# Performance work log

Measured on AMD Instinct MI355X. Metric: run time of the kernel, lower is better.

Reference implementation:

```python
"""One post-norm DeepNorm hybrid decoder layer with two parallel causal convolutional token mixers.

Token-mixing sublayer (parallel branches, Griffin-style gated merge):
  p = x @ w_in                      one combined input projection, columns split into
      [B_a | C_a | v_a | val_b | gate_b | g_a | g_b]
  mixer A (short gated conv): y_a = w_out_a( B_a * conv3_causal( C_a * v_a ) )
  mixer B (Conformer conv module): y_b = w_out_b( swish( LN_c( conv31_causal( GLU(val_b, gate_b) ) ) ) )
  merged = sigmoid(g_a) * y_a + sigmoid(g_b) * y_b ;  mix = merged @ w_o
  x1 = LayerNorm(alpha * x + mix)
Channel-mixing sublayer (squared-ReLU MLP):
  x2 = LayerNorm(alpha * x1 + relu(x1 @ w_up)^2 @ w_down)
alpha = (2*DEPTH)^(1/4); output projections initialised scaled by (8*DEPTH)^(-1/4).

Input  x: (BATCH, SEQ, D_MODEL) float32.  Output: (BATCH, SEQ, D_MODEL).
"""
import jax, jax.numpy as jnp
from jax import lax
import numpy as np

D_MODEL = 1024
BATCH = 4
SEQ = 8192
DEPTH = 1

D_A = D_MODEL
D_B = D_MODEL
CONV_A_WIDTH = 3
CONV_B_WIDTH = 31
D_FF = 4 * D_MODEL
LN_EPS = 1e-5
ALPHA = (2.0 * DEPTH) ** 0.25
BETA = (8.0 * DEPTH) ** -0.25
W_IN_COLS = 3 * D_A + 2 * D_B + 2 * D_MODEL


def layernorm(x, gamma, beta):
    xf = x.astype(jnp.float32)
    mu = jnp.mean(xf, axis=-1, keepdims=True)
    var = jnp.mean(jnp.square(xf - mu), axis=-1, keepdims=True)
    y = (xf - mu) * lax.rsqrt(var + LN_EPS)
    y = y * gamma.astype(jnp.float32) + beta.astype(jnp.float32)
    return y.astype(x.dtype)


def causal_depthwise_conv(x, w):
    """x: (B, S, C), w: (K, C). out[t] = sum_k w[k] * x[t - K + 1 + k] (zero for t<0)."""
    k = w.shape[0]
    c = x.shape[-1]
    return lax.conv_general_dilated(
        x, w[:, None, :].astype(x.dtype),
        window_strides=(1,),
        padding=[(k - 1, 0)],
        dimension_numbers=("NWC", "WIO", "NWC"),
        feature_group_count=c,
    )


def setup_inputs(seed: int = 0) -> dict:
    key = jax.random.key(seed)
    ks = jax.random.split(key, 20)
    f32 = jnp.float32
    nrm = lambda k, shape, scale: jax.random.normal(k, shape, f32) * scale
    return {
        "x": jax.random.normal(ks[0], (BATCH, SEQ, D_MODEL), f32),
        "w_in": nrm(ks[1], (D_MODEL, W_IN_COLS), D_MODEL ** -0.5),
        "conv_a_w": nrm(ks[2], (CONV_A_WIDTH, D_A), CONV_A_WIDTH ** -0.5),
        "w_out_a": nrm(ks[3], (D_A, D_MODEL), BETA * D_A ** -0.5),
        "conv_b_w": nrm(ks[4], (CONV_B_WIDTH, D_B), CONV_B_WIDTH ** -0.5),
        "conv_b_bias": nrm(ks[5], (D_B,), 0.02),
        "ln_b_gamma": 1.0 + nrm(ks[6], (D_B,), 0.02),
        "ln_b_beta": nrm(ks[7], (D_B,), 0.02),
        "w_out_b": nrm(ks[8], (D_B, D_MODEL), BETA * D_B ** -0.5),
        "w_o": nrm(ks[9], (D_MODEL, D_MODEL), BETA * D_MODEL ** -0.5),
        "ln1_gamma": 1.0 + nrm(ks[10], (D_MODEL,), 0.02),
        "ln1_beta": nrm(ks[11], (D_MODEL,), 0.02),
        "w_up": nrm(ks[12], (D_MODEL, D_FF), D_MODEL ** -0.5),
        "w_down": nrm(ks[13], (D_FF, D_MODEL), BETA * D_FF ** -0.5),
        "ln2_gamma": 1.0 + nrm(ks[14], (D_MODEL,), 0.02),
        "ln2_beta": nrm(ks[15], (D_MODEL,), 0.02),
    }


def token_mixer(x, w_in, conv_a_w, w_out_a, conv_b_w, conv_b_bias,
                ln_b_gamma, ln_b_beta, w_out_b, w_o):
    p = jnp.einsum("bsd,dc->bsc", x, w_in)
    splits = np.cumsum([D_A, D_A, D_A, D_B, D_B, D_MODEL])
    b_a, c_a, v_a, val_b, gate_b, g_a, g_b = jnp.split(p, splits, axis=-1)

    y_a = b_a * causal_depthwise_conv(c_a * v_a, conv_a_w)
    y_a = jnp.einsum("bsc,cd->bsd", y_a, w_out_a)

    u = val_b * jax.nn.sigmoid(gate_b)
    u = causal_depthwise_conv(u, conv_b_w) + conv_b_bias.astype(u.dtype)
    u = jax.nn.silu(layernorm(u, ln_b_gamma, ln_b_beta))
    y_b = jnp.einsum("bsc,cd->bsd", u, w_out_b)

    merged = jax.nn.sigmoid(g_a) * y_a + jax.nn.sigmoid(g_b) * y_b
    return jnp.einsum("bsd,de->bse", merged, w_o)


def channel_mixer(x, w_up, w_down):
    h = jnp.square(jax.nn.relu(jnp.einsum("bsd,df->bsf", x, w_up)))
    return jnp.einsum("bsf,fd->bsd", h, w_down)


def reference(x, w_in, conv_a_w, w_out_a, conv_b_w, conv_b_bias, ln_b_gamma,
              ln_b_beta, w_out_b, w_o, ln1_gamma, ln1_beta, w_up, w_down,
              ln2_gamma, ln2_beta):
    alpha = jnp.asarray(ALPHA, dtype=x.dtype)
    for _ in range(DEPTH):
        mix = token_mixer(x, w_in, conv_a_w, w_out_a, conv_b_w, conv_b_bias,
                          ln_b_gamma, ln_b_beta, w_out_b, w_o)
        x = layernorm(alpha * x + mix, ln1_gamma, ln1_beta)
        ff = channel_mixer(x, w_up, w_down)
        x = layernorm(alpha * x + ff, ln2_gamma, ln2_beta)
    return x
```

## Files before the change

### kernel.hip

```cpp
#include <hip/hip_runtime.h>
#include <hip/hip_cooperative_groups.h>
#include <cstdio>
#include <cstdint>
namespace cg = cooperative_groups;

namespace pg8 {
#define PG8_LAS __attribute__((address_space(3)))
typedef unsigned short bf16_t;
typedef short bf16x8 __attribute__((ext_vector_type(8)));
typedef float f32x4 __attribute__((ext_vector_type(4)));
typedef float f32x2 __attribute__((ext_vector_type(2)));
typedef unsigned u32x4 __attribute__((ext_vector_type(4)));
constexpr int BM = 256, BK = 64, HALF = 128, HTB = HALF * BK * 2, STAGE_BYTES = 8 * HTB, NXCD = 8, WGM = 8;

__host__ __device__ __forceinline__ int lds_byte(int r, int c) { const int st = (r >> 4) * 2 + (c >> 5), rr = r & 15, cc = c & 31, ob = rr * 64 + cc * 2; return st * 1024 + (ob ^ (((ob >> 9) & 1) << 5)); }
__host__ __device__ __forceinline__ void stage_rc(int b, int& R, int& C) { const int st = b / 1024, sb = b % 1024, swz = sb ^ (((sb >> 9) & 1) << 5); R = (st >> 1) * 16 + swz / 64; C = (st & 1) * 32 + (swz % 64) / 2; }
__host__ __device__ __forceinline__ int perm32(int rho) { const int n = rho >> 4, i = rho & 15; return 8 * (i >> 2) + 4 * n + (i & 3); }

struct Unit { int pm, pn; };
struct Gemm { const bf16_t* A; const bf16_t* Bt; int M, N, K, lda, ldb; };

struct StaticOrder {
    int nM, nN, nwg, G, c;
    __host__ __device__ void init(int M, int N, int G_, int c_) { nM = M / BM; nN = N / BM; nwg = nM * nN; G = G_; c = c_; }
    __host__ __device__ bool next(int i, Unit& u) const {
        const long L = (long)i * G + c; if (L >= nwg) return false;
        int wgid = (int)L; { const int q = nwg / NXCD, r = nwg % NXCD, xcd = wgid % NXCD, off = wgid / NXCD; wgid = (xcd < r ? xcd * (q + 1) : r * (q + 1) + (xcd - r) * q) + off; }
        const int nig = WGM * nN, gid = wgid / nig, fm = gid * WGM, gsz = (nM - fm) < WGM ? (nM - fm) : WGM;
        u.pm = fm + ((wgid % nig) % gsz); u.pn = (wgid % nig) / gsz; return true;
    }
};

__device__ __forceinline__ unsigned cvt_pk_bf16(float lo, float hi) { unsigned r; asm volatile("v_cvt_pk_bf16_f32 %0, %1, %2" : "=v"(r) : "v"(lo), "v"(hi)); return r; }
__device__ __forceinline__ float sigm(float x) { return __builtin_amdgcn_rcpf(1.0f + __builtin_amdgcn_exp2f(-1.4426950408889634f * x)); }
__device__ __forceinline__ f32x4 sigm4(f32x4 v) { return (f32x4){sigm(v[0]), sigm(v[1]), sigm(v[2]), sigm(v[3])}; }
__device__ __forceinline__ u32x4 pack8(f32x4 v0, f32x4 v1) { u32x4 w; w.x = cvt_pk_bf16(v0[0], v0[1]); w.y = cvt_pk_bf16(v0[2], v0[3]); w.z = cvt_pk_bf16(v1[0], v1[1]); w.w = cvt_pk_bf16(v1[2], v1[3]); return w; }
__device__ __forceinline__ void unpack8(u32x4 w, f32x4& v0, f32x4& v1) {
    v0[0] = __uint_as_float(w.x << 16); v0[1] = __uint_as_float(w.x & 0xffff0000u); v0[2] = __uint_as_float(w.y << 16); v0[3] = __uint_as_float(w.y & 0xffff0000u);
    v1[0] = __uint_as_float(w.z << 16); v1[1] = __uint_as_float(w.z & 0xffff0000u); v1[2] = __uint_as_float(w.w << 16); v1[3] = __uint_as_float(w.w & 0xffff0000u);
}

struct EpiP1 {
    static constexpr bool PERM = true, AFTER_DRAIN = false;
    bf16_t* P5; size_t seg; int ldc;
    __device__ __forceinline__ void operator()(const f32x4 (&acc)[2][2][4][2], const Unit& u, int wr, int wc, int fr, int fq) const {
        const int row0 = u.pm * BM + wr * 64 + fr, pn = u.pn;
        if (pn < 4 || pn >= 20) {
            bf16_t* base = P5 + (pn < 4 ? (size_t)0 : (pn < 24 ? 3 * seg : 4 * seg)); const int colt = pn < 4 ? pn * 256 : (pn < 24 ? (pn - 20) * 256 : (pn - 24) * 256); const bool sg = pn >= 20;
            const int col0 = colt + wc * 32 + 8 * fq;
#pragma unroll
            for (int ai = 0; ai < 2; ++ai)
#pragma unroll
                for (int m = 0; m < 4; ++m) { bf16_t* rowp = base + (size_t)(row0 + ai * HALF + m * 16) * ldc + col0;
#pragma unroll
                    for (int bj = 0; bj < 2; ++bj) { f32x4 v0 = acc[ai][bj][m][0], v1 = acc[ai][bj][m][1];
                        if (sg) { v0 = sigm4(v0); v1 = sigm4(v1); }
                        *(u32x4*)(rowp + bj * HALF) = pack8(v0, v1); } }
        } else {
            const bool glu = pn >= 12; bf16_t* base = P5 + (glu ? 2 * seg : seg); const int t = glu ? pn - 12 : pn - 4; const int col0 = t * 128 + wc * 32 + 8 * fq;
#pragma unroll
            for (int ai = 0; ai < 2; ++ai)
#pragma unroll
                for (int m = 0; m < 4; ++m) { bf16_t* rowp = base + (size_t)(row0 + ai * HALF + m * 16) * ldc + col0;
                    f32x4 a0 = acc[ai][0][m][0], a1 = acc[ai][0][m][1], b0 = acc[ai][1][m][0], b1 = acc[ai][1][m][1];
                    if (glu) { b0 = sigm4(b0); b1 = sigm4(b1); }
                    *(u32x4*)rowp = pack8(a0 * b0, a1 * b1); }
        }
    }
};
struct EpiGateA {
    static constexpr bool PERM = true, AFTER_DRAIN = false;
    const bf16_t* SG; float* T; int ldc;
    __device__ __forceinline__ void operator()(const f32x4 (&acc)[2][2][4][2], const Unit& u, int wr, int wc, int fr, int fq) const {
        const int row0 = u.pm * BM + wr * 64 + fr, col0 = u.pn * BM + wc * 32 + 8 * fq;
#pragma unroll
        for (int ai = 0; ai < 2; ++ai)
#pragma unroll
            for (int m = 0; m < 4; ++m) { const size_t off = (size_t)(row0 + ai * HALF + m * 16) * ldc + col0;
#pragma unroll
                for (int bj = 0; bj < 2; ++bj) { f32x4 g0, g1; unpack8(*(const u32x4*)(SG + off + bj * HALF), g0, g1);
                    *(f32x4*)(T + off + bj * HALF) = g0 * acc[ai][bj][m][0]; *(f32x4*)(T + off + bj * HALF + 4) = g1 * acc[ai][bj][m][1]; } }
    }
};
struct EpiGateB {
    static constexpr bool PERM = true, AFTER_DRAIN = false;
    const bf16_t* SG; const float* T; bf16_t* O; int ldc;
    __device__ __forceinline__ void operator()(const f32x4 (&acc)[2][2][4][2], const Unit& u, int wr, int wc, int fr, int fq) const {
        const int row0 = u.pm * BM + wr * 64 + fr, col0 = u.pn * BM + wc * 32 + 8 * fq;
#pragma unroll
        for (int ai = 0; ai < 2; ++ai)
#pragma unroll
            for (int m = 0; m < 4; ++m) { const size_t off = (size_t)(row0 + ai * HALF + m * 16) * ldc + col0;
#pragma unroll
                for (int bj = 0; bj < 2; ++bj) { f32x4 g0, g1; unpack8(*(const u32x4*)(SG + off + bj * HALF), g0, g1);
                    const f32x4 t0 = *(const f32x4*)(T + off + bj * HALF), t1 = *(const f32x4*)(T + off + bj * HALF + 4);
                    *(u32x4*)(O + off + bj * HALF) = pack8(t0 + g0 * acc[ai][bj][m][0], t1 + g1 * acc[ai][bj][m][1]); } }
    }
};
struct EpiRes {
    static constexpr bool PERM = false, AFTER_DRAIN = false;
    const float* base; float* out; int ldc; float alpha;
    __device__ __forceinline__ void operator()(const f32x4 (&acc)[2][2][4][2], const Unit& u, int wr, int wc, int fr, int fq) const {
        const int row0 = u.pm * BM + wr * 64 + fr, col0 = u.pn * BM + wc * 32 + 4 * fq;
#pragma unroll
        for (int ai = 0; ai < 2; ++ai)
#pragma unroll
            for (int m = 0; m < 4; ++m) { const size_t off = (size_t)(row0 + ai * HALF + m * 16) * ldc + col0;
#pragma unroll
                for (int bj = 0; bj < 2; ++bj)
#pragma unroll
                    for (int n = 0; n < 2; ++n) { const f32x4 b = *(const f32x4*)(base + off + bj * HALF + n * 16);
                        *(f32x4*)(out + off + bj * HALF + n * 16) = b * alpha + acc[ai][bj][m][n]; } }
    }
};
struct EpiRelu2 {
    static constexpr bool PERM = true, AFTER_DRAIN = false;
    bf16_t* O; int ldc;
    __device__ __forceinline__ void operator()(const f32x4 (&acc)[2][2][4][2], const Unit& u, int wr, int wc, int fr, int fq) const {
        const int row0 = u.pm * BM + wr * 64 + fr, col0 = u.pn * BM + wc * 32 + 8 * fq;
#pragma unroll
        for (int ai = 0; ai < 2; ++ai)
#pragma unroll
            for (int m = 0; m < 4; ++m) { bf16_t* rowp = O + (size_t)(row0 + ai * HALF + m * 16) * ldc + col0;
#pragma unroll
                for (int bj = 0; bj < 2; ++bj) { f32x4 v0 = acc[ai][bj][m][0], v1 = acc[ai][bj][m][1];
                    v0 = __builtin_elementwise_max(v0, (f32x4){0.f, 0.f, 0.f, 0.f}); v1 = __builtin_elementwise_max(v1, (f32x4){0.f, 0.f, 0.f, 0.f});
                    *(u32x4*)(rowp + bj * HALF) = pack8(v0 * v0, v1 * v1); } }
    }
};

template <class Epi, class Sched, bool ALIGN_EPI>
__device__ __forceinline__ void gemm_phase(PG8_LAS unsigned char* lds, const Gemm g, const Sched& S, const Epi& E) {
    const int tid = threadIdx.x, wid = __builtin_amdgcn_readfirstlane(tid >> 6), lane = tid & 63, wr = wid >> 2, wc = wid & 3, fr = lane & 15, fq = lane >> 4;
    const int K = g.K, nt = K / BK;
    unsigned voffA[2], voffB[2];
#pragma unroll
    for (int i = 0; i < 2; ++i) { int R, C; stage_rc(tid * 16 + i * 8192, R, C); const int Rb = Epi::PERM ? ((R & ~31) + perm32(R & 31)) : R;
        voffA[i] = (unsigned)(R * g.lda + C) * 2u; voffB[i] = (unsigned)(Rb * g.ldb + C) * 2u; }
    const size_t kstep = (size_t)(BK * 2);
    const size_t hstepA = (size_t)HALF * g.lda * 2, hstepB = (size_t)HALF * g.ldb * 2;
    const size_t tstepA = 2 * hstepA, tstepB = 2 * hstepB;
    const unsigned ldsw = (unsigned)wid * 1024u;
    const int aoff = lds_byte(wr * 64 + fr, fq * 8), boff = lds_byte(wc * 32 + fr, fq * 8);
#define PG8_SA(b, h) (((b) * 2 + (h)) * HTB)
#define PG8_SB(b, h) ((4 + (b) * 2 + (h)) * HTB)
#define PG8_STAGE(bufoff, gbase, voff) do { _Pragma("unroll") for (int _i = 0; _i < 2; ++_i) \
        __builtin_amdgcn_global_load_lds((const unsigned*)((const char*)(gbase) + (voff)[_i]), (PG8_LAS unsigned*)(lds + (bufoff) + ldsw + _i * 8192), 16, 0, 0); } while (0)
#define PG8_LDA(dst, b, h) do { _Pragma("unroll") for (int m = 0; m < 4; ++m) _Pragma("unroll") for (int k = 0; k < 2; ++k) dst[m][k] = *(const PG8_LAS bf16x8*)(lds + PG8_SA(b, h) + aoff + m * 2048 + k * 1024); } while (0)
#define PG8_LDB(dst, b, h) do { _Pragma("unroll") for (int n = 0; n < 2; ++n) _Pragma("unroll") for (int k = 0; k < 2; ++k) dst[n][k] = *(const PG8_LAS bf16x8*)(lds + PG8_SB(b, h) + boff + n * 2048 + k * 1024); } while (0)
#define PG8_MMA(ai, bj, At, Bt) do { __builtin_amdgcn_s_setprio(1); _Pragma("unroll") for (int m = 0; m < 4; ++m) _Pragma("unroll") for (int n = 0; n < 2; ++n) _Pragma("unroll") for (int k = 0; k < 2; ++k) \
        acc[ai][bj][m][n] = __builtin_amdgcn_mfma_f32_16x16x32_bf16(Bt[n][k], At[m][k], acc[ai][bj][m][n], 0, 0, 0); __builtin_amdgcn_s_setprio(0); } while (0)
#define PG8_WAIT_V(n) asm volatile("s_waitcnt vmcnt(" #n ")" ::: "memory")
#define PG8_WAIT_L(n) asm volatile("s_waitcnt lgkmcnt(" #n ")" ::: "memory")
#define PG8_BAR __builtin_amdgcn_s_barrier()
#define PG8_SCHED __builtin_amdgcn_sched_barrier(0)
    Unit cur, nxt; int ui = 0;
    if (!S.next(0, cur)) return;
    f32x4 acc[2][2][4][2];
#pragma unroll
    for (int a = 0; a < 2; ++a)
#pragma unroll
        for (int b = 0; b < 2; ++b)
#pragma unroll
            for (int m = 0; m < 4; ++m)
#pragma unroll
                for (int n = 0; n < 2; ++n) acc[a][b][m][n] = (f32x4){0.f, 0.f, 0.f, 0.f};
    bf16x8 At[4][2], B0[2][2], B1[2][2];
    const char* cA = (const char*)g.A + (size_t)cur.pm * tstepA; const char* cB = (const char*)g.Bt + (size_t)cur.pn * tstepB;
    PG8_STAGE(PG8_SB(0, 0), cB, voffB); PG8_STAGE(PG8_SB(0, 1), cB + hstepB, voffB); PG8_STAGE(PG8_SA(0, 0), cA, voffA); PG8_STAGE(PG8_SA(0, 1), cA + hstepA, voffA);
    if (wr == 1) PG8_BAR;
    PG8_WAIT_V(2); PG8_BAR;
    PG8_STAGE(PG8_SB(1, 0), cB + kstep, voffB); PG8_STAGE(PG8_SA(1, 0), cA + kstep, voffA); PG8_STAGE(PG8_SB(1, 1), cB + hstepB + kstep, voffB);
    PG8_WAIT_V(6); PG8_BAR;
    for (;;) {
        const bool has_next = S.next(ui + 1, nxt);
        const char* nA = has_next ? (const char*)g.A + (size_t)nxt.pm * tstepA : cA; const char* nB = has_next ? (const char*)g.Bt + (size_t)nxt.pn * tstepB : cB;
        for (int t = 0; t < nt; t += 2) {
            const bool last = (t == nt - 2);
            const char* a1 = cA + (size_t)(t + 1) * kstep;
            const char* a2 = last ? nA : cA + (size_t)(t + 2) * kstep; const char* b2 = last ? nB : cB + (size_t)(t + 2) * kstep;
            const char* a3 = a2 + kstep; const char* b3 = b2 + kstep;
            PG8_LDB(B0, 0, 0); PG8_LDB(B1, 0, 1); PG8_SCHED; PG8_LDA(At, 0, 0); PG8_STAGE(PG8_SA(1, 1), a1 + hstepA, voffA);
            PG8_WAIT_V(8); PG8_WAIT_L(0); PG8_BAR; PG8_MMA(0, 0, At, B0); PG8_MMA(0, 1, At, B1); PG8_BAR; PG8_SCHED;
            PG8_LDA(At, 0, 1); PG8_STAGE(PG8_SB(0, 0), b2, voffB); PG8_STAGE(PG8_SB(0, 1), b2 + hstepB, voffB); PG8_STAGE(PG8_SA(0, 0), a2, voffA);
            PG8_WAIT_V(8); PG8_WAIT_L(0); PG8_BAR; PG8_MMA(1, 0, At, B0); PG8_MMA(1, 1, At, B1); PG8_BAR; PG8_SCHED;
            PG8_LDB(B0, 1, 0); PG8_LDB(B1, 1, 1); PG8_SCHED; PG8_LDA(At, 1, 0); PG8_STAGE(PG8_SA(0, 1), a2 + hstepA, voffA);
            PG8_WAIT_V(8); PG8_WAIT_L(0); PG8_BAR; PG8_MMA(0, 0, At, B0); PG8_MMA(0, 1, At, B1); PG8_BAR; PG8_SCHED;
            PG8_LDA(At, 1, 1); PG8_STAGE(PG8_SB(1, 0), b3, voffB); PG8_STAGE(PG8_SB(1, 1), b3 + hstepB, voffB); PG8_STAGE(PG8_SA(1, 0), a3, voffA);
            PG8_WAIT_V(8); PG8_WAIT_L(0); PG8_BAR; PG8_MMA(1, 0, At, B0); PG8_MMA(1, 1, At, B1); PG8_BAR; PG8_SCHED;
        }
        if constexpr (ALIGN_EPI) { if (wr == 0) PG8_BAR; }
        E(acc, cur, wr, wc, fr, fq);
        if (!has_next) break;
#pragma unroll
        for (int a = 0; a < 2; ++a)
#pragma unroll
            for (int b = 0; b < 2; ++b)
#pragma unroll
                for (int m = 0; m < 4; ++m)
#pragma unroll
                    for (int n = 0; n < 2; ++n) acc[a][b][m][n] = (f32x4){0.f, 0.f, 0.f, 0.f};
        cur = nxt; cA = nA; cB = nB; ++ui;
        if constexpr (ALIGN_EPI) { if (wr == 1) PG8_BAR; }
    }
    PG8_WAIT_V(0);
    if constexpr (!ALIGN_EPI) { if (wr == 0) PG8_BAR; }
    PG8_BAR;
#undef PG8_SA
#undef PG8_SB
#undef PG8_STAGE
#undef PG8_LDA
#undef PG8_LDB
#undef PG8_MMA
#undef PG8_WAIT_V
#undef PG8_WAIT_L
#undef PG8_BAR
#undef PG8_SCHED
}
}

constexpr int NWAVES = 8;
constexpr int BATCH = 4, SEQ = 8192, D = 1024, FF = 4096, NIN = 7 * D;
constexpr int M = BATCH * SEQ;
constexpr float LN_EPS = 1e-5f;
constexpr float ALPHA = 1.189207115002721f;
constexpr int TT = 32;
constexpr size_t MiB = 1u << 20;
constexpr size_t WS_WIN = 1 * MiB, WS_WAB = 15 * MiB, WS_WO = 19 * MiB, WS_WUP = 21 * MiB, WS_WDN = 29 * MiB;
constexpr size_t WS_XB = 40 * MiB;
constexpr size_t WS_BA = 104 * MiB, WS_CV = 168 * MiB, WS_U0 = 232 * MiB, WS_SGA = 296 * MiB, WS_SGB = 360 * MiB;
constexpr size_t WS_T = 104 * MiB;
constexpr size_t WS_MG = 40 * MiB;
constexpr size_t WS_X1B = 104 * MiB;
constexpr size_t WS_H = 168 * MiB;
constexpr size_t WS_END = 424 * MiB;
constexpr int LDS_BYTES = 147456;

#define GAS __attribute__((address_space(1)))
#define LAS __attribute__((address_space(3)))
typedef unsigned short bf16;
typedef unsigned v4u __attribute__((ext_vector_type(4)));
typedef unsigned v2u __attribute__((ext_vector_type(2)));
typedef float f32x4 __attribute__((ext_vector_type(4)));
typedef float f32x2 __attribute__((ext_vector_type(2)));
#define LDS_WAIT() asm volatile("s_waitcnt lgkmcnt(0)" ::: "memory")
__device__ __forceinline__ unsigned f2bf(float f) { unsigned u = __builtin_bit_cast(unsigned, f); return (u + 0x7fffu + ((u >> 16) & 1u)) >> 16; }
__device__ __forceinline__ unsigned pk2(float lo, float hi) { return f2bf(lo) | (f2bf(hi) << 16); }

struct Frame {
    LAS unsigned char* lds;
    int tid, lane, wave, vcu, G;
    const float *x, *w_in, *conv_a_w, *w_out_a, *conv_b_w, *conv_b_bias, *lnb_g, *lnb_b, *w_out_b, *w_o, *ln1_g, *ln1_b, *w_up, *w_down, *ln2_g, *ln2_b;
    float* out;
    bf16 *WIN, *WAB, *WO, *WUP, *WDN, *XB, *BA, *CV, *U0, *SGA, *SGB, *MG, *X1B, *HB;
    float* T;
};

__device__ __forceinline__ float wave_sum(float v) {
#pragma unroll
    for (int o = 1; o < 64; o <<= 1) v += __shfl_xor(v, o);
    return v;
}
__device__ __forceinline__ void p0_transpose_item(const float* W, int N, bf16* WT, int ldt, int koff, int k0, int n0, int drow0, LAS float* scr, int lane) {
#pragma unroll 8
    for (int i = 0; i < 32; ++i) { const int kk = 2 * i + (lane >> 5); scr[kk * 33 + (lane & 31)] = W[(size_t)(k0 + kk) * N + n0 + (lane & 31)]; }
    LDS_WAIT(); asm volatile("" ::: "memory");
    const int c = lane & 7;
#pragma unroll
    for (int j = 0; j < 4; ++j) { const int n = (lane >> 3) + 8 * j; const LAS float* s = scr + (8 * c) * 33 + n;
        v4u o; o.x = pk2(s[0 * 33], s[1 * 33]); o.y = pk2(s[2 * 33], s[3 * 33]); o.z = pk2(s[4 * 33], s[5 * 33]); o.w = pk2(s[6 * 33], s[7 * 33]);
        *(GAS v4u*)(WT + (size_t)(drow0 + n) * ldt + koff + k0 + 8 * c) = o; }
    LDS_WAIT(); asm volatile("" ::: "memory");
}
__device__ __forceinline__ int win_row(int n0) {
    const int seg = n0 >> 10, j = n0 & 1023;
    if (seg == 0) return j;
    if (seg == 1) return 1024 + (j >> 7) * 256 + (j & 127);
    if (seg == 2) return 1024 + (j >> 7) * 256 + 128 + (j & 127);
    if (seg == 3) return 3072 + (j >> 7) * 256 + (j & 127);
    if (seg == 4) return 3072 + (j >> 7) * 256 + 128 + (j & 127);
    if (seg == 5) return 5120 + j;
    return 6144 + j;
}
__device__ __forceinline__ void p0_prologue(Frame& F) {
    LAS float* scr = (LAS float*)(F.lds + F.wave * 16384);
    const int gw = F.vcu * NWAVES + F.wave, NGW = F.G * NWAVES;
    constexpr int I_IN = (D / 64) * (NIN / 32), I_SQ = (D / 64) * (D / 32), I_UP = (D / 64) * (FF / 32), I_DN = (FF / 64) * (D / 32);
    constexpr int NITEMS = I_IN + 3 * I_SQ + I_UP + I_DN;
    for (int it = gw; it < NITEMS; it += NGW) {
        int r = it;
        if (r < I_IN) { const int nb = NIN / 32, k0 = 64 * (r / nb), n0 = 32 * (r % nb); p0_transpose_item(F.w_in, NIN, F.WIN, D, 0, k0, n0, win_row(n0), scr, F.lane); continue; } r -= I_IN;
        if (r < I_SQ) { const int nb = D / 32, k0 = 64 * (r / nb), n0 = 32 * (r % nb); p0_transpose_item(F.w_out_a, D, F.WAB, 2 * D, 0, k0, n0, n0, scr, F.lane); continue; } r -= I_SQ;
        if (r < I_SQ) { const int nb = D / 32, k0 = 64 * (r / nb), n0 = 32 * (r % nb); p0_transpose_item(F.w_out_b, D, F.WAB, 2 * D, D, k0, n0, n0, scr, F.lane); continue; } r -= I_SQ;
        if (r < I_SQ) { const int nb = D / 32, k0 = 64 * (r / nb), n0 = 32 * (r % nb); p0_transpose_item(F.w_o, D, F.WO, D, 0, k0, n0, n0, scr, F.lane); continue; } r -= I_SQ;
        if (r < I_UP) { const int nb = FF / 32, k0 = 64 * (r / nb), n0 = 32 * (r % nb); p0_transpose_item(F.w_up, FF, F.WUP, D, 0, k0, n0, n0, scr, F.lane); continue; } r -= I_UP;
        { const int nb = D / 32, k0 = 64 * (r / nb), n0 = 32 * (r % nb); p0_transpose_item(F.w_down, D, F.WDN, FF, 0, k0, n0, n0, scr, F.lane); }
    }
    const size_t ngrp = (size_t)M * D / 8, nthr = (size_t)F.G * NWAVES * 64;
    for (size_t i = (size_t)blockIdx.x * (NWAVES * 64) + F.tid; i < ngrp; i += nthr) {
        const f32x4 a = *(const GAS f32x4*)(F.x + i * 8), b = *(const GAS f32x4*)(F.x + i * 8 + 4);
        v4u o; o.x = pk2(a[0], a[1]); o.y = pk2(a[2], a[3]); o.z = pk2(b[0], b[1]); o.w = pk2(b[2], b[3]);
        *(GAS v4u*)(F.XB + i * 8) = o;
    }
}


template <int R> struct ConvRows {
    static __device__ __forceinline__ void run(f32x2 (&acc)[TT], const f32x2 (&wb)[31], const GAS unsigned* up, bool first) {
        unsigned raw = 0u;
        if (R >= 30 || !first) raw = up[(ptrdiff_t)(R - 30) * (D / 2)];
        const f32x2 xv = (f32x2){__uint_as_float(raw << 16), __uint_as_float(raw & 0xffff0000u)};
        constexpr int TLO = R > 30 ? R - 30 : 0, THI = R < TT - 1 ? R : TT - 1;
#pragma unroll
        for (int t = TLO; t <= THI; ++t) acc[t] = acc[t] + wb[R - t] * xv;
        ConvRows<R + 1>::run(acc, wb, up, first);
    }
};
template <> struct ConvRows<TT + 30> { static __device__ __forceinline__ void run(f32x2 (&)[TT], const f32x2 (&)[31], const GAS unsigned*, bool) {} };

__device__ __forceinline__ void p2_mixers(Frame& F, bf16* YU) {
    const int tid = F.tid;
    f32x2 wb[31];
#pragma unroll
    for (int k = 0; k < 31; ++k) wb[k] = *(const GAS f32x2*)(F.conv_b_w + k * D + 2 * tid);
    const f32x2 bias = *(const GAS f32x2*)(F.conv_b_bias + 2 * tid), gam = *(const GAS f32x2*)(F.lnb_g + 2 * tid), bet = *(const GAS f32x2*)(F.lnb_b + 2 * tid);
    const f32x2 wa0 = *(const GAS f32x2*)(F.conv_a_w + 2 * tid), wa1 = *(const GAS f32x2*)(F.conv_a_w + D + 2 * tid), wa2 = *(const GAS f32x2*)(F.conv_a_w + 2 * D + 2 * tid);
    LAS float* red = (LAS float*)F.lds;
    LAS float* stats = red + 2 * TT * 520;
    for (int ch = blockIdx.x; ch < M / TT; ch += F.G) {
        const int t0 = ch * TT; const bool first = (t0 % SEQ) == 0;
        f32x2 acc[TT];
#pragma unroll
        for (int t = 0; t < TT; ++t) acc[t] = bias;
        const GAS unsigned* up = (const GAS unsigned*)F.U0 + ((size_t)t0 * (D / 2) + tid);
        ConvRows<0>::run(acc, wb, up, first);
#pragma unroll
        for (int t = 0; t < TT; ++t) { red[(2 * t) * 520 + tid] = acc[t].x + acc[t].y; red[(2 * t + 1) * 520 + tid] = acc[t].x * acc[t].x + acc[t].y * acc[t].y; }
        __syncthreads();
        {
            const int v = tid >> 3, seg = tid & 7; float a = 0.f;
#pragma unroll 16
            for (int i = 0; i < 64; ++i) a += red[v * 520 + seg + 8 * i];
            a += __shfl_xor(a, 1); a += __shfl_xor(a, 2); a += __shfl_xor(a, 4);
            const float other = __shfl_xor(a, 8);
            if ((tid & 15) == 0) { const float mean = a * (1.f / D); const float var = fmaxf(other * (1.f / D) - mean * mean, 0.f); stats[v] = mean; stats[v + 1] = 1.0f / sqrtf(var + LN_EPS); }
        }
        __syncthreads();
        GAS unsigned* yb = (GAS unsigned*)YU + ((size_t)t0 * D + D / 2 + tid);
#pragma unroll
        for (int t = 0; t < TT; ++t) { const float mean = stats[2 * t], rstd = stats[2 * t + 1];
            f32x2 y = (acc[t] - mean) * rstd * gam + bet;
            y.x = y.x * pg8::sigm(y.x); y.y = y.y * pg8::sigm(y.y);
            yb[(size_t)t * D] = pk2(y.x, y.y); }
        const GAS unsigned* cp = (const GAS unsigned*)F.CV + ((size_t)t0 * (D / 2) + tid);
        const GAS unsigned* bp = (const GAS unsigned*)F.BA + ((size_t)t0 * (D / 2) + tid);
        GAS unsigned* ya = (GAS unsigned*)YU + ((size_t)t0 * D + tid);
        unsigned r2 = 0u, r1 = 0u;
        if (!first) { r2 = cp[-(ptrdiff_t)(2 * (D / 2))]; r1 = cp[-(ptrdiff_t)(D / 2)]; }
        f32x2 c2 = (f32x2){__uint_as_float(r2 << 16), __uint_as_float(r2 & 0xffff0000u)}, c1 = (f32x2){__uint_as_float(r1 << 16), __uint_as_float(r1 & 0xffff0000u)};
#pragma unroll 8
        for (int t = 0; t < TT; ++t) { const unsigned rc = cp[(size_t)t * (D / 2)], rb = bp[(size_t)t * (D / 2)];
            const f32x2 c0 = (f32x2){__uint_as_float(rc << 16), __uint_as_float(rc & 0xffff0000u)}, b = (f32x2){__uint_as_float(rb << 16), __uint_as_float(rb & 0xffff0000u)};
            const f32x2 y = b * (wa0 * c2 + wa1 * c1 + wa2 * c0);
            ya[(size_t)t * D] = pk2(y.x, y.y); c2 = c1; c1 = c0; }
    }
}

__device__ __forceinline__ void ln_rows(Frame& F, const float* src, const float* gamma, const float* beta, float* dstf, bf16* dstb) {
    const int gw = F.vcu * NWAVES + F.wave, NGW = F.G * NWAVES;
    f32x4 g[4], b[4];
#pragma unroll
    for (int j = 0; j < 4; ++j) { g[j] = *((const GAS f32x4*)gamma + F.lane + 64 * j); b[j] = *((const GAS f32x4*)beta + F.lane + 64 * j); }
    for (int m = gw; m < M; m += NGW) {
        const GAS f32x4* xr = (const GAS f32x4*)(src + (size_t)m * D) + F.lane;
        f32x4 v[4]; float s = 0.f;
#pragma unroll
        for (int j = 0; j < 4; ++j) { v[j] = xr[64 * j]; s += (v[j].x + v[j].y) + (v[j].z + v[j].w); }
        const float mean = wave_sum(s) * (1.f / D); float s2 = 0.f;
#pragma unroll
        for (int j = 0; j < 4; ++j) { v[j] = v[j] - mean; s2 += (v[j].x * v[j].x + v[j].y * v[j].y) + (v[j].z * v[j].z + v[j].w * v[j].w); }
        const float rstd = 1.f / sqrtf(wave_sum(s2) * (1.f / D) + LN_EPS);
        GAS f32x4* of = (GAS f32x4*)(dstf + (size_t)m * D) + F.lane;
#pragma unroll
        for (int j = 0; j < 4; ++j) { v[j] = v[j] * rstd * g[j] + b[j]; of[64 * j] = v[j]; }
        if (dstb) { GAS v2u* ob = (GAS v2u*)(dstb + (size_t)m * D) + F.lane;
#pragma unroll
            for (int j = 0; j < 4; ++j) { v2u w; w.x = pk2(v[j].x, v[j].y); w.y = pk2(v[j].z, v[j].w); ob[64 * j] = w; } }
    }
}

struct Args { const float* in[16]; float* out; unsigned char* ws; };

__global__ void __launch_bounds__(NWAVES * 64, 2) mega_fwd(Args args) {
    extern __shared__ __attribute__((aligned(16))) unsigned char lds[];
    cg::grid_group grid = cg::this_grid();
    Frame F;
    F.lds = (LAS unsigned char*)lds;
    F.tid = threadIdx.x; F.lane = F.tid & 63; F.wave = __builtin_amdgcn_readfirstlane(F.tid >> 6);
    F.G = gridDim.x; { const int bx = blockIdx.x; F.vcu = (F.G % 8 == 0) ? (bx % 8) * (F.G / 8) + bx / 8 : bx; }
    unsigned char* ws = args.ws;
    F.x = args.in[0]; F.w_in = args.in[1]; F.conv_a_w = args.in[2]; F.w_out_a = args.in[3]; F.conv_b_w = args.in[4]; F.conv_b_bias = args.in[5];
    F.lnb_g = args.in[6]; F.lnb_b = args.in[7]; F.w_out_b = args.in[8]; F.w_o = args.in[9]; F.ln1_g = args.in[10]; F.ln1_b = args.in[11];
    F.w_up = args.in[12]; F.w_down = args.in[13]; F.ln2_g = args.in[14]; F.ln2_b = args.in[15]; F.out = args.out;
    F.WIN = (bf16*)(ws + WS_WIN); F.WAB = (bf16*)(ws + WS_WAB); F.WO = (bf16*)(ws + WS_WO); F.WUP = (bf16*)(ws + WS_WUP); F.WDN = (bf16*)(ws + WS_WDN);
    F.XB = (bf16*)(ws + WS_XB); F.BA = (bf16*)(ws + WS_BA); F.CV = (bf16*)(ws + WS_CV); F.U0 = (bf16*)(ws + WS_U0); F.SGA = (bf16*)(ws + WS_SGA); F.SGB = (bf16*)(ws + WS_SGB);
    F.MG = (bf16*)(ws + WS_MG); F.X1B = (bf16*)(ws + WS_X1B); F.HB = (bf16*)(ws + WS_H); F.T = (float*)(ws + WS_T);
    bf16* YU = (bf16*)F.out;

    p0_prologue(F);
    grid.sync();
    { pg8::Gemm g{F.XB, F.WIN, M, NIN, D, D, D}; pg8::StaticOrder S; S.init(M, NIN, F.G, (int)blockIdx.x);
      pg8::EpiP1 E{F.BA, (size_t)(WS_CV - WS_BA) / 2, D};
      static_assert(WS_CV - WS_BA == WS_U0 - WS_CV && WS_U0 - WS_CV == WS_SGA - WS_U0 && WS_SGA - WS_U0 == WS_SGB - WS_SGA, "P1 outputs equally spaced");
      pg8::gemm_phase<pg8::EpiP1, pg8::StaticOrder, true>(F.lds, g, S, E); }
    grid.sync();
    p2_mixers(F, YU);
    grid.sync();
    { pg8::Gemm g{YU, F.WAB, M, D, D, 2 * D, 2 * D}; pg8::StaticOrder S; S.init(M, D, F.G, (int)blockIdx.x);
      pg8::EpiGateA E{F.SGA, F.T, D};
      pg8::gemm_phase<pg8::EpiGateA, pg8::StaticOrder, true>(F.lds, g, S, E); }
    grid.sync();
    { pg8::Gemm g{YU + D, F.WAB + D, M, D, D, 2 * D, 2 * D}; pg8::StaticOrder S; S.init(M, D, F.G, (int)blockIdx.x);
      pg8::EpiGateB E{F.SGB, F.T, F.MG, D};
      pg8::gemm_phase<pg8::EpiGateB, pg8::StaticOrder, true>(F.lds, g, S, E); }
    grid.sync();
    { pg8::Gemm g{F.MG, F.WO, M, D, D, D, D}; pg8::StaticOrder S; S.init(M, D, F.G, (int)blockIdx.x);
      pg8::EpiRes E{F.x, F.out, D, ALPHA};
      pg8::gemm_phase<pg8::EpiRes, pg8::StaticOrder, true>(F.lds, g, S, E); }
    grid.sync();
    ln_rows(F, F.out, F.ln1_g, F.ln1_b, F.out, F.X1B);
    grid.sync();
    { pg8::Gemm g{F.X1B, F.WUP, M, FF, D, D, D}; pg8::StaticOrder S; S.init(M, FF, F.G, (int)blockIdx.x);
      pg8::EpiRelu2 E{F.HB, FF};
      pg8::gemm_phase<pg8::EpiRelu2, pg8::StaticOrder, true>(F.lds, g, S, E); }
    grid.sync();
    { pg8::Gemm g{F.HB, F.WDN, M, D, FF, FF, FF}; pg8::StaticOrder S; S.init(M, D, F.G, (int)blockIdx.x);
      pg8::EpiRes E{F.out, F.out, D, ALPHA};
      pg8::gemm_phase<pg8::EpiRes, pg8::StaticOrder, true>(F.lds, g, S, E); }
    grid.sync();
    ln_rows(F, F.out, F.ln2_g, F.ln2_b, F.out, nullptr);
}

extern "C" void kernel_launch(void* const* d_in, const int* in_sizes, int n_in, void* d_out, int out_size, void* d_ws, size_t ws_size, hipStream_t stream) {
    static int grid = 0;
    if (grid == 0) {
        if (n_in != 16 || in_sizes[0] != M * D || out_size != M * D || ws_size < WS_END) { fprintf(stderr, "kernel_launch: unexpected shapes (n_in %d, in0 %d, out %d, ws %zu)\n", n_in, n_in > 0 ? in_sizes[0] : -1, out_size, ws_size); grid = -1; return; }
        int dev = 0, cus = 0, per_cu = 0;
        if (hipGetDevice(&dev) != hipSuccess || hipDeviceGetAttribute(&cus, hipDeviceAttributeMultiprocessorCount, dev) != hipSuccess) { grid = -1; return; }
        if (hipFuncSetAttribute((const void*)mega_fwd, hipFuncAttributeMaxDynamicSharedMemorySize, LDS_BYTES) != hipSuccess) { fprintf(stderr, "kernel_launch: hipFuncSetAttribute failed\n"); grid = -1; return; }
        if (hipOccupancyMaxActiveBlocksPerMultiprocessor(&per_cu, (const void*)mega_fwd, NWAVES * 64, LDS_BYTES) != hipSuccess || per_cu < 1) { fprintf(stderr, "kernel_launch: occupancy query failed (%d)\n", per_cu); (void)hipGetLastError(); per_cu = 1; }
        grid = cus * (per_cu > 1 ? 1 : per_cu);
    }
    if (grid < 0) return;
    Args a{};
    for (int i = 0; i < 16; ++i) a.in[i] = (const float*)d_in[i];
    a.out = (float*)d_out; a.ws = (unsigned char*)d_ws;
    void* kargs[] = {&a};
    hipError_t e = hipLaunchCooperativeKernel((const void*)mega_fwd, dim3(grid), dim3(NWAVES * 64), kargs, LDS_BYTES, stream);
    if (e != hipSuccess) fprintf(stderr, "kernel_launch: cooperative launch failed: %s (grid %d)\n", hipGetErrorString(e), grid);
}
```

Measured before the change: 1.687 ms.

## Replace cooperative grid syncs with hierarchical per-XCD atomic barrier

Swaps the eight grid.sync() calls between phases for a custom two-level barrier. Blocks first count arrivals per XCD, then the last arriver of each XCD joins a top-level counter and releases the others through a per-XCD generation word. The goal is to cut cross-die atomic contention and the latency of each grid-wide barrier. In exchange it adds a control area in the workspace that is zeroed by block 0 and relies on a timeout fallback. The first barrier also spins until the per-XCD counts sum to the grid size, which is fragile if the initialisation ordering is wrong.

```diff
diff --git a/kernel.hip b/kernel.hip
--- a/kernel.hip
+++ b/kernel.hip
@@ -226,6 +226,7 @@
 constexpr float ALPHA = 1.189207115002721f;
 constexpr int TT = 32;
 constexpr size_t MiB = 1u << 20;
+constexpr size_t WS_CTL = 0; constexpr int CW_BAR = 4096, CTL_WORDS = 16384;
 constexpr size_t WS_WIN = 1 * MiB, WS_WAB = 15 * MiB, WS_WO = 19 * MiB, WS_WUP = 21 * MiB, WS_WDN = 29 * MiB;
 constexpr size_t WS_XB = 40 * MiB;
 constexpr size_t WS_BA = 104 * MiB, WS_CV = 168 * MiB, WS_U0 = 232 * MiB, WS_SGA = 296 * MiB, WS_SGB = 360 * MiB;
@@ -235,6 +236,7 @@
 constexpr size_t WS_H = 168 * MiB;
 constexpr size_t WS_END = 424 * MiB;
 constexpr int LDS_BYTES = 147456;
+constexpr int MISC_OFF = LDS_BYTES - 128;
 
 #define GAS __attribute__((address_space(1)))
 #define LAS __attribute__((address_space(3)))
@@ -246,6 +248,75 @@
 #define LDS_WAIT() asm volatile("s_waitcnt lgkmcnt(0)" ::: "memory")
 __device__ __forceinline__ unsigned f2bf(float f) { unsigned u = __builtin_bit_cast(unsigned, f); return (u + 0x7fffu + ((u >> 16) & 1u)) >> 16; }
 __device__ __forceinline__ unsigned pk2(float lo, float hi) { return f2bf(lo) | (f2bf(hi) << 16); }
+
+#define RLX_AGENT __ATOMIC_RELAXED, __HIP_MEMORY_SCOPE_AGENT
+#define XB_TMO      128
+#define XB_XCNT(j)  (256  + 64 * (j))
+#define XB_XSUB(j)  (1280 + 64 * (j))
+#define XB_XGEN(j)  (2304 + 64 * (j))
+#define XB_TOP      3328
+#define XB_TOPGEN   3392
+#define XCD_BAR_WORDS 3456
+#define XB_SPIN_CAP (1u << 18)
+
+__device__ __forceinline__ unsigned xb_ld(unsigned* p)              { return __hip_atomic_load(p, __ATOMIC_RELAXED, __HIP_MEMORY_SCOPE_AGENT); }
+__device__ __forceinline__ unsigned xb_add(unsigned* p, unsigned v) { return __hip_atomic_fetch_add(p, v, __ATOMIC_RELAXED, __HIP_MEMORY_SCOPE_AGENT); }
+__device__ __forceinline__ unsigned xb_xcc_id() { return (unsigned)__builtin_amdgcn_s_getreg((3 << 11) | 20) & 0xFu; }
+#define XB_SPIN(cond, bar) do { unsigned _sp = 0; while (cond) { __builtin_amdgcn_s_sleep(1); \
+    if ((++_sp & 255u) == 0u) { if (xb_ld(&(bar)[XB_TMO])) break; if (_sp > XB_SPIN_CAP) { atomicAdd(&(bar)[XB_TMO], 1u); break; } } } } while (0)
+
+struct XcdBarrier {
+    unsigned* bar; unsigned x;
+    volatile LAS unsigned* st;
+};
+
+__device__ __forceinline__ XcdBarrier xcd_barrier_post(unsigned* bar, volatile LAS unsigned* st) {
+    XcdBarrier b; b.bar = bar; b.x = xb_xcc_id(); b.st = st;
+    if (threadIdx.x == 0) (void)xb_add(&bar[XB_XCNT(b.x)], 1u);
+    return b;
+}
+__device__ __forceinline__ void xcd_barrier_complete(unsigned* bar, unsigned x, unsigned& nloc, unsigned& nx) {
+    const unsigned G = gridDim.x * gridDim.y * gridDim.z;
+    unsigned sum, cnt, mine, sp = 0u;
+    for (;;) {
+        sum = 0u; cnt = 0u; mine = 0u;
+#pragma unroll
+        for (unsigned j = 0; j < 16; ++j) { const unsigned c = xb_ld(&bar[XB_XCNT(j)]); sum += c; cnt += (c > 0u) ? 1u : 0u; mine = (j == x) ? c : mine; }
+        if (sum == G) break;
+        __builtin_amdgcn_s_sleep(1);
+        if ((++sp & 255u) == 0u) { if (xb_ld(&bar[XB_TMO])) break; if (sp > XB_SPIN_CAP) { atomicAdd(&bar[XB_TMO], 1u); break; } }
+    }
+    nloc = mine > 0u ? mine : 1u; nx = cnt > 0u ? cnt : 1u;
+}
+
+__device__ __forceinline__ void xcd_barrier(const XcdBarrier& b) {
+    asm volatile("s_waitcnt vmcnt(0)" ::: "memory");
+    __syncthreads();
+    if (threadIdx.x == 0) {
+        unsigned* bar = b.bar;
+        __builtin_amdgcn_s_waitcnt(0);
+        unsigned nloc = b.st[0], nx = b.st[1];
+        if (nloc == 0u) { xcd_barrier_complete(bar, b.x, nloc, nx); b.st[0] = nloc; b.st[1] = nx; }
+        const unsigned old = xb_add(&bar[XB_XSUB(b.x)], 1u);
+        const unsigned gen = old / nloc;
+        if (old + 1u == (gen + 1u) * nloc) {
+            __builtin_amdgcn_fence(__ATOMIC_RELEASE, "agent");
+            asm volatile("s_waitcnt vmcnt(0)" ::: "memory");
+            const unsigned og = xb_add(&bar[XB_TOP], 1u);
+            const unsigned tg = og / nx;
+            if (og + 1u == (tg + 1u) * nx) xb_add(&bar[XB_TOPGEN], 1u);
+            else XB_SPIN(xb_ld(&bar[XB_TOPGEN]) == tg, bar);
+            __builtin_amdgcn_fence(__ATOMIC_ACQUIRE, "agent");
+            xb_add(&bar[XB_XGEN(b.x)], 1u);
+            asm volatile("s_waitcnt vmcnt(0)" ::: "memory");
+        } else {
+            XB_SPIN(xb_ld(&bar[XB_XGEN(b.x)]) == gen, bar);
+            __builtin_amdgcn_fence(__ATOMIC_ACQUIRE, "agent");
+            asm volatile("s_waitcnt vmcnt(0)" ::: "memory");
+        }
+    }
+    __syncthreads();
+}
 
 struct Frame {
     LAS unsigned char* lds;
@@ -407,37 +478,41 @@
     F.MG = (bf16*)(ws + WS_MG); F.X1B = (bf16*)(ws + WS_X1B); F.HB = (bf16*)(ws + WS_H); F.T = (float*)(ws + WS_T);
     bf16* YU = (bf16*)F.out;
 
+    unsigned* ctl = (unsigned*)(ws + WS_CTL);
+    if (blockIdx.x == 0) for (int i = F.tid; i < CTL_WORDS; i += NWAVES * 64) ctl[i] = 0u;
+    if (F.tid < 32) ((volatile LAS unsigned*)(F.lds + MISC_OFF))[F.tid] = 0u;
     p0_prologue(F);
     grid.sync();
+    const XcdBarrier bar = xcd_barrier_post(ctl + CW_BAR, (volatile LAS unsigned*)(F.lds + MISC_OFF));
     { pg8::Gemm g{F.XB, F.WIN, M, NIN, D, D, D}; pg8::StaticOrder S; S.init(M, NIN, F.G, (int)blockIdx.x);
       pg8::EpiP1 E{F.BA, (size_t)(WS_CV - WS_BA) / 2, D};
       static_assert(WS_CV - WS_BA == WS_U0 - WS_CV && WS_U0 - WS_CV == WS_SGA - WS_U0 && WS_SGA - WS_U0 == WS_SGB - WS_SGA, "P1 outputs equally spaced");
       pg8::gemm_phase<pg8::EpiP1, pg8::StaticOrder, true>(F.lds, g, S, E); }
-    grid.sync();
+    xcd_barrier(bar);
     p2_mixers(F, YU);
-    grid.sync();
+    xcd_barrier(bar);
     { pg8::Gemm g{YU, F.WAB, M, D, D, 2 * D, 2 * D}; pg8::StaticOrder S; S.init(M, D, F.G, (int)blockIdx.x);
       pg8::EpiGateA E{F.SGA, F.T, D};
       pg8::gemm_phase<pg8::EpiGateA, pg8::StaticOrder, true>(F.lds, g, S, E); }
-    grid.sync();
+    xcd_barrier(bar);
     { pg8::Gemm g{YU + D, F.WAB + D, M, D, D, 2 * D, 2 * D}; pg8::StaticOrder S; S.init(M, D, F.G, (int)blockIdx.x);
       pg8::EpiGateB E{F.SGB, F.T, F.MG, D};
       pg8::gemm_phase<pg8::EpiGateB, pg8::StaticOrder, true>(F.lds, g, S, E); }
-    grid.sync();
+    xcd_barrier(bar);
     { pg8::Gemm g{F.MG, F.WO, M, D, D, D, D}; pg8::StaticOrder S; S.init(M, D, F.G, (int)blockIdx.x);
       pg8::EpiRes E{F.x, F.out, D, ALPHA};
       pg8::gemm_phase<pg8::EpiRes, pg8::StaticOrder, true>(F.lds, g, S, E); }
-    grid.sync();
+    xcd_barrier(bar);
     ln_rows(F, F.out, F.ln1_g, F.ln1_b, F.out, F.X1B);
-    grid.sync();
+    xcd_barrier(bar);
     { pg8::Gemm g{F.X1B, F.WUP, M, FF, D, D, D}; pg8::StaticOrder S; S.init(M, FF, F.G, (int)blockIdx.x);
       pg8::EpiRelu2 E{F.HB, FF};
       pg8::gemm_phase<pg8::EpiRelu2, pg8::StaticOrder, true>(F.lds, g, S, E); }
-    grid.sync();
+    xcd_barrier(bar);
     { pg8::Gemm g{F.HB, F.WDN, M, D, FF, FF, FF}; pg8::StaticOrder S; S.init(M, D, F.G, (int)blockIdx.x);
       pg8::EpiRes E{F.out, F.out, D, ALPHA};
       pg8::gemm_phase<pg8::EpiRes, pg8::StaticOrder, true>(F.lds, g, S, E); }
-    grid.sync();
+    xcd_barrier(bar);
     ln_rows(F, F.out, F.ln2_g, F.ln2_b, F.out, nullptr);
 }
 
```

Measured after the change: 1.493 ms. 1.13x faster.
